# Kernel tuning notes

Hardware: AMD Instinct MI355X
Metric: run time of the kernel (lower is better)

The kernel has to match this reference:

```python
import jax, jax.numpy as jnp
from jax import lax
import numpy as np


D_MODEL = 2048
BATCH = 4
SEQ = 2048
DEPTH = 4

GRID_W = 64
CTX_LEN = 256
F32 = jnp.float32

N_BRANCH = 4
RMS_EPS = 1e-6
CONV_DIM = 512
CONV_WIDTH = 31
LN_EPS = 1e-5
SSD_HEADS = 12
SSD_HEAD_DIM = 64
SSD_DIM = SSD_HEADS * SSD_HEAD_DIM
SSD_GROUPS = 4
SSD_STATE = 128
SSD_CONV = 5
SSD_CHUNK = 128
SSD_XBC = SSD_DIM + 2 * SSD_GROUPS * SSD_STATE
SSD_IN = SSD_DIM + SSD_XBC + 2 * SSD_HEADS
FOURIER_GROUPS = 4
FOURIER_GROUP_DIM = 128
FOURIER_DIM = FOURIER_GROUPS * FOURIER_GROUP_DIM
RWKV_HEADS = 8
RWKV_HEAD_DIM = 64
RWKV_DIM = RWKV_HEADS * RWKV_HEAD_DIM
DECAY_LORA = 64
ICL_LORA = 64
GATE_LORA = 128
GN_EPS = 64e-5
RWKV_IN = 3 * RWKV_DIM + 2 * DECAY_LORA + ICL_LORA + GATE_LORA
RWKV_OFFSETS = [RWKV_DIM, 2 * RWKV_DIM, 3 * RWKV_DIM, 3 * RWKV_DIM + DECAY_LORA, 3 * RWKV_DIM + 2 * DECAY_LORA, 3 * RWKV_DIM + 2 * DECAY_LORA + ICL_LORA]
REC_IN = SSD_IN + RWKV_IN
IN_OFFSETS = [SSD_IN, REC_IN, REC_IN + 2 * CONV_DIM, REC_IN + 2 * CONV_DIM + FOURIER_DIM]
IN_DIM = REC_IN + 2 * CONV_DIM + FOURIER_DIM + N_BRANCH * D_MODEL
D_FF = 4 * D_MODEL


def rms_norm(v, g):
    vf = v.astype(F32)
    y = vf * lax.rsqrt(jnp.mean(vf * vf, axis=-1, keepdims=True) + RMS_EPS)
    return (y * g.astype(F32)).astype(v.dtype)


def layer_norm(v, g, b, eps):
    vf = v.astype(F32)
    mu = jnp.mean(vf, axis=-1, keepdims=True)
    var = jnp.mean(jnp.square(vf - mu), axis=-1, keepdims=True)
    return ((vf - mu) * lax.rsqrt(var + eps) * g.astype(F32) + b.astype(F32)).astype(v.dtype)


def _flip(t):
    return jnp.flip(t, axis=1)


def dwconv1d(v, w, bias):
    k, ch = w.shape
    y = lax.conv_general_dilated(v, w.astype(v.dtype)[:, None, :], (1,), [((k - 1) // 2, k // 2)],
                                 dimension_numbers=('NWC', 'WIO', 'NWC'), feature_group_count=ch)
    return y + bias.astype(v.dtype)


def token_shift(v):
    z = jnp.zeros_like(v[:, :1])
    prev = jnp.concatenate([z, v[:, :-1]], axis=1)
    nxt = jnp.concatenate([v[:, 1:], z], axis=1)
    return 0.5 * (prev + nxt) - v


def to_cols(t, rows):
    b, l, ch = t.shape
    return t.reshape(b, rows, GRID_W, ch).transpose(0, 2, 1, 3).reshape(b, l, ch)


def to_rows(t, rows):
    b, l, ch = t.shape
    return t.reshape(b, GRID_W, rows, ch).transpose(0, 2, 1, 3).reshape(b, l, ch)


def segsum(a):
    t = a.shape[-1]
    cs = jnp.cumsum(a, axis=-1)
    diff = cs[..., :, None] - cs[..., None, :]
    return jnp.where(jnp.tril(jnp.ones((t, t), dtype=bool)), diff, -jnp.inf)


def ssd_scan(xs, dt, A, Bm, Cm, h0, need_y):
    b, l, nh, p = xs.shape
    g, n = Bm.shape[2], Bm.shape[3]
    r = nh // g
    c, q = l // SSD_CHUNK, SSD_CHUNK
    xd = (xs * dt[..., None]).reshape(b, c, q, g, r, p)
    a = (dt * A).reshape(b, c, q, g, r)
    a_cs = jnp.cumsum(a, axis=2)
    Bc = Bm.reshape(b, c, q, g, n)
    decay_s = jnp.exp(a_cs[:, :, -1:] - a_cs)
    states = jnp.einsum('bcsgn,bcsgrp->bcgrpn', Bc, xd * decay_s[..., None])
    states = jnp.concatenate([h0.reshape(b, 1, g, r, p, n), states], axis=1)
    chunk_tot = jnp.pad(a_cs[:, :, -1], ((0, 0), (1, 0), (0, 0), (0, 0))).transpose(0, 2, 3, 1)
    decay_c = jnp.exp(segsum(chunk_tot))
    states = jnp.einsum('bgrzc,bcgrpn->bzgrpn', decay_c, states)
    final = states[:, -1].reshape(b, nh, p, n)
    if not need_y:
        return None, final
    Cc = Cm.reshape(b, c, q, g, n)
    L = jnp.exp(segsum(a.transpose(0, 3, 4, 1, 2)))
    CB = jnp.einsum('bclgn,bcsgn->bgcls', Cc, Bc)
    y_diag = jnp.einsum('bgrcls,bcsgrp->bclgrp', CB[:, :, None] * L, xd)
    y_off = jnp.einsum('bclgn,bcgrpn->bclgrp', Cc, states[:, :-1]) * jnp.exp(a_cs)[..., None]
    return (y_diag + y_off).reshape(b, l, nh, p), final


def ssd_branch(u, uc, ctx_out, conv_w, conv_b, A_log, dt_bias, D_skip, norm_g, w_out):
    A = -jnp.exp(A_log.astype(F32))
    dtb = dt_bias.astype(F32)
    Dsk = D_skip.astype(F32)[:, None]

    def prep(v):
        b, l, _ = v.shape
        z, xbc, dt = jnp.split(v, [SSD_DIM, SSD_DIM + SSD_XBC], axis=-1)
        xbc = jax.nn.silu(dwconv1d(xbc, conv_w, conv_b)).astype(F32)
        xs, Bm, Cm = jnp.split(xbc, [SSD_DIM, SSD_DIM + SSD_GROUPS * SSD_STATE], axis=-1)
        xs = xs.reshape(b, l, SSD_HEADS, SSD_HEAD_DIM)
        Bm = Bm.reshape(b, l, SSD_GROUPS, SSD_STATE)
        Cm = Cm.reshape(b, l, SSD_GROUPS, SSD_STATE)
        dt = jax.nn.softplus(dt.astype(F32).reshape(b, l, 2, SSD_HEADS) + dtb)
        return z, xs, Bm, Cm, dt

    def run(v, h0f, h0b, need_y):
        z, xs, Bm, Cm, dt = prep(v)
        yf, sf = ssd_scan(xs, dt[:, :, 0], A[0], Bm, Cm, h0f, need_y)
        yb, sb = ssd_scan(_flip(xs), _flip(dt[:, :, 1]), A[1], _flip(Bm), _flip(Cm), h0b, need_y)
        if not need_y:
            return None, sf, sb
        y = yf + _flip(yb) + Dsk * xs
        y = y.reshape(z.shape).astype(z.dtype) * jax.nn.silu(z)
        return rms_norm(y, norm_g) @ w_out, sf, sb

    h0 = jnp.zeros((u.shape[0], SSD_HEADS, SSD_HEAD_DIM, SSD_STATE), F32)
    yc, sf, sb = run(uc, h0, h0, ctx_out)
    y, _, _ = run(u, sf, sb, True)
    return y, yc


def rwkv7_scan(r, w, k, v, kk, ka, S0, readout):
    def step(S, inp):
        r_t, w_t, k_t, v_t, kk_t, ka_t = inp
        sa = jnp.einsum('bhvk,bhk->bhv', S, -kk_t)
        S = S * w_t[:, :, None, :] + sa[..., None] * ka_t[:, :, None, :] + v_t[..., None] * k_t[:, :, None, :]
        y = jnp.einsum('bhvk,bhk->bhv', S, r_t) if readout else None
        return S, y
    seq = tuple(jnp.moveaxis(t, 1, 0) for t in (r, w, k, v, kk, ka))
    S, ys = lax.scan(step, S0, seq)
    return (jnp.moveaxis(ys, 0, 1) if readout else None), S


def rwkv_branch(u, uc, rows, ctx_out, mu, w0, w2, a0, a2, g2, k_k, k_a, r_k, ln_g, ln_b, w_out):
    def prep(v):
        b, l, _ = v.shape
        v = v + token_shift(v) * mu
        r, k, vv, wf, wb, al, gl = jnp.split(v, RWKV_OFFSETS, axis=-1)
        heads = lambda t: t.astype(F32).reshape(b, l, RWKV_HEADS, RWKV_HEAD_DIM)

        def decay(lo, d):
            wl = -jax.nn.softplus(-(w0[d] + jnp.tanh(lo) @ w2[d])) - 0.5
            return heads(jnp.exp(-jnp.exp(wl.astype(F32))))
        a = jax.nn.sigmoid(a0 + al @ a2)
        kk = heads(k * k_k)
        kk = kk * lax.rsqrt(jnp.sum(kk * kk, axis=-1, keepdims=True) + 1e-12)
        kmod = heads(k * (1 + (a - 1) * k_a))
        g = jax.nn.sigmoid(gl) @ g2
        return heads(r), decay(wf, 0), decay(wb, 1), kmod, heads(vv), kk, kk * heads(a), g

    def run(v, S0f, S0b, need_y):
        b, l, _ = v.shape
        r, wf, wb, k, vv, kk, ka, g = prep(v)
        yf, Sf = rwkv7_scan(r, wf, k, vv, kk, ka, S0f, need_y)
        yb, Sb = rwkv7_scan(*(_flip(t) for t in (r, wb, k, vv, kk, ka)), S0b, need_y)
        if not need_y:
            return None, Sf, Sb
        y = yf + _flip(yb)
        m = jnp.mean(y, axis=-1, keepdims=True)
        var = jnp.mean(jnp.square(y - m), axis=-1, keepdims=True)
        y = ((y - m) * lax.rsqrt(var + GN_EPS)).reshape(b, l, RWKV_DIM) * ln_g + ln_b
        bonus = (jnp.sum(r * k * r_k, axis=-1, keepdims=True) * vv).reshape(b, l, RWKV_DIM)
        return ((y + bonus) * g).astype(v.dtype), Sf, Sb

    S0 = jnp.zeros((u.shape[0], RWKV_HEADS, RWKV_HEAD_DIM, RWKV_HEAD_DIM), F32)
    oc, Sf, Sb = run(uc, S0, S0, ctx_out)
    o, _, _ = run(to_cols(u, rows), Sf, Sb, True)
    y = to_rows(o, rows) @ w_out
    yc = oc @ w_out if ctx_out else None
    return y, yc


def conformer_branch(u, seg, conv_w, conv_b, ln_g, ln_b, w_out):
    b, l, _ = u.shape
    val, gate = jnp.split(u, 2, axis=-1)
    v = (val * jax.nn.sigmoid(gate)).reshape(-1, seg, CONV_DIM)
    v = dwconv1d(v, conv_w, conv_b).reshape(b, l, CONV_DIM)
    v = layer_norm(v, ln_g, ln_b, LN_EPS)
    return jax.nn.silu(v) @ w_out


def fourier_branch(u, w_out):
    b, l, _ = u.shape
    uf = u.astype(F32).reshape(b, l, FOURIER_GROUPS, FOURIER_GROUP_DIM)
    y = jnp.fft.fftn(uf, axes=(1, 3), norm='ortho').real
    return y.reshape(b, l, FOURIER_DIM).astype(u.dtype) @ w_out


def gated_merge(gate_pre, branches, w_o):
    b, l, _ = gate_pre.shape
    gates = jax.nn.sigmoid(gate_pre).reshape(b, l, N_BRANCH, D_MODEL)
    m = gates[:, :, 0] * branches[0]
    for i in range(1, N_BRANCH):
        m = m + gates[:, :, i] * branches[i]
    return m @ w_o


def hybrid_mixer(h, hc, rows, ctx_out, w_in, conv_p, ssd_p, fourier_out, rwkv_p, w_o):
    u = h @ w_in
    uc = hc @ (w_in if ctx_out else w_in[:, :REC_IN])
    u_ssd, u_rwkv, u_conv, u_fft, u_gate = jnp.split(u, IN_OFFSETS, axis=-1)
    uc_ssd, uc_rwkv = uc[..., :SSD_IN], uc[..., SSD_IN:REC_IN]
    p_ssd, pc_ssd = ssd_branch(u_ssd, uc_ssd, ctx_out, *ssd_p)
    p_rwkv, pc_rwkv = rwkv_branch(u_rwkv, uc_rwkv, rows, ctx_out, *rwkv_p)
    p_conv = conformer_branch(u_conv, GRID_W, *conv_p)
    p_fft = fourier_branch(u_fft, fourier_out)
    y = gated_merge(u_gate, (p_conv, p_ssd, p_fft, p_rwkv), w_o)
    if not ctx_out:
        return y, None
# ... rest of the reference not shown
```

## Files before the change

### kernel.hip

```cpp
#include <hip/hip_runtime.h>
#include <cstdio>
#include <cstdint>
namespace pg8 {
#define PG8_LAS __attribute__((address_space(3)))
typedef unsigned short bf16_t;
typedef short bf16x8 __attribute__((ext_vector_type(8)));
typedef float f32x4 __attribute__((ext_vector_type(4)));
typedef unsigned u32x4 __attribute__((ext_vector_type(4)));
constexpr int BM = 256, BK = 64, HALF = 128, HTB = HALF * BK * 2  , STAGE_BYTES = 8 * HTB, NXCD = 8, WGM = 8;

__host__ __device__ __forceinline__ int lds_byte(int r, int c) { const int st = (r >> 4) * 2 + (c >> 5), rr = r & 15, cc = c & 31, ob = rr * 64 + cc * 2; return st * 1024 + (ob ^ (((ob >> 9) & 1) << 5)); }
__host__ __device__ __forceinline__ void stage_rc(int b, int& R, int& C) { const int st = b / 1024, sb = b % 1024, swz = sb ^ (((sb >> 9) & 1) << 5); R = (st >> 1) * 16 + swz / 64; C = (st & 1) * 32 + (swz % 64) / 2; }
__host__ __device__ __forceinline__ int perm32(int rho) { const int n = rho >> 4, i = rho & 15; return 8 * (i >> 2) + 4 * n + (i & 3); }

struct Unit { int pm, pn, kind; };
struct Gemm { const bf16_t* A; const bf16_t* Bt; int M, N, K; };

struct StaticOrder {
    int nM, nN, nwg, G, c;
    __host__ __device__ void init(int M, int N, int G_, int c_) { nM = M / BM; nN = N / BM; nwg = nM * nN; G = G_; c = c_; }
    __host__ __device__ bool next(int i, Unit& u) const {
        const long L = (long)i * G + c; if (L >= nwg) return false;
        int wgid = (int)L; { const int q = nwg / NXCD, r = nwg % NXCD, xcd = wgid % NXCD, off = wgid / NXCD; wgid = (xcd < r ? xcd * (q + 1) : r * (q + 1) + (xcd - r) * q) + off; }
        const int nig = WGM * nN, gid = wgid / nig, fm = gid * WGM, gsz = (nM - fm) < WGM ? (nM - fm) : WGM;
// ... 297 lines not shown
constexpr size_t OFF_W = 20 * MiB, W_LAYER = 139 * MiB;
constexpr size_t WO_IN = 0, WO_FFT = 54 * MiB, WO_CAT = 58 * MiB  , WO_O = 67 * MiB, WO_UP = 75 * MiB, WO_DN = 107 * MiB;
constexpr size_t OFF_X = 576 * MiB;
constexpr size_t OFF_H = 648 * MiB;
constexpr size_t OFF_U = 684 * MiB;
constexpr size_t OFF_HB = OFF_U;
constexpr size_t OFF_MISC = 927 * MiB;
constexpr size_t OFF_VTL = 945 * MiB;
constexpr size_t OFF_VTC = 961 * MiB;
constexpr size_t OFF_ACAT = 963 * MiB;
constexpr int AC_CONV = 0, AC_SSD = 512, AC_FFT = 1280, AC_RWKV = 1792, ACW = 2304;
constexpr size_t OFF_XBC = 1004 * MiB;
constexpr size_t OFF_DTA = 1036 * MiB;
constexpr size_t OFF_YSSD = 1038 * MiB;
constexpr size_t OFF_RW = 1092 * MiB, RW_ARR = 18 * MiB;
constexpr size_t OFF_RSC = 1254 * MiB;
constexpr size_t OFF_YRW = 1255 * MiB;
constexpr size_t OFF_MBUF = 1291 * MiB;
constexpr size_t OFF_M = 1363 * MiB;
constexpr size_t OFF_Y = 1399 * MiB;
constexpr size_t OFF_WLT = 1471 * MiB;
constexpr size_t OFF_YC = 1473 * MiB;
constexpr size_t WS_END = 1537 * MiB;
constexpr int CW_Q = 8192;
constexpr int CW_BAR = 4096;
constexpr int RING_BYTES = 131072, MISC_OFF = RING_BYTES + 320, LDS_BYTES = 147456;

__device__ __forceinline__ float bf2f(unsigned short b) { return __uint_as_float((unsigned)b << 16); }
__device__ __forceinline__ float bflo(unsigned u) { return __uint_as_float(u << 16); }
__device__ __forceinline__ float bfhi(unsigned u) { return __uint_as_float(u & 0xffff0000u); }
// ... 249 lines not shown
            const unsigned og = xb_add(&bar[XB_TOP], 1u);
            const unsigned tg = og / nx;
            if (og + 1u == (tg + 1u) * nx) xb_add(&bar[XB_TOPGEN], 1u);
            else XB_SPIN(xb_ld(&bar[XB_TOPGEN]) == tg, bar);
            __builtin_amdgcn_fence(__ATOMIC_ACQUIRE, "agent");
            xb_add(&bar[XB_XGEN(b.x)], 1u);
            asm volatile("s_waitcnt vmcnt(0)" ::: "memory");
        } else {
            XB_SPIN(xb_ld(&bar[XB_XGEN(b.x)]) == gen, bar);
            __builtin_amdgcn_fence(__ATOMIC_ACQUIRE, "agent");
            asm volatile("s_waitcnt vmcnt(0)" ::: "memory");
        }
    }
    __syncthreads();
}

typedef short bf16x8 __attribute__((ext_vector_type(8)));
constexpr int RP_PITCH = 516, ACT_PITCH = 328;
__device__ __forceinline__ void rwkv_prep_item(KArgs a, int l, int item, LAS unsigned char* lds, int tid, int lane, int wave) {
    unsigned char* ws = a->ws;
    const bf16* U = (const bf16*)(ws + OFF_U); const float* MISC = (const float*)(ws + OFF_MISC);
    const int b = item / 144, j0 = (item % 144) * 16; const bool isctx = j0 < LCTX;
    LAS float* RP = (LAS float*)lds;
    LAS float* KP = RP + 16 * RP_PITCH; LAS float* VP = KP + 16 * RP_PITCH;
    LAS bf16* ACT = (LAS bf16*)(lds + 3 * 16 * RP_PITCH * 4);
    const float* mu = a->in[I_RMU] + l * 1856;
    for (int idx = tid; idx < 16 * 192; idx += NTHR) { const int i = idx / 192, c8 = idx % 192, jj = j0 + i;
        const bool hp = isctx ? (jj - 1 >= 0) : (jj - 1 >= LCTX), hn = isctx ? (jj + 1 < LCTX) : (jj + 1 < RJ);
        const v4u c = *(const v4u*)(U + (size_t)rwkv_tok(b, jj) * NU + URKV + c8 * 8);
        v4u p = (v4u){0u, 0u, 0u, 0u}, n = p;
// ... 23 lines not shown
        for (int nt = 0; nt < 4; ++nt) acc[o][nt] = (f32x4){0.f, 0.f, 0.f, 0.f};
    {
        const bf16* WLT = (const bf16*)(ws + OFF_WLT) + (size_t)l * 512 * 320 + (size_t)(64 * wave + fr) * 320 + fq * 8;
#pragma unroll
        for (int ks = 0; ks < 10; ++ks) { const int o = ks < 2 ? 0 : (ks < 4 ? 1 : (ks < 6 ? 2 : 3));
            const bf16x8 af = *(const LAS bf16x8*)(ACT + fr * ACT_PITCH + ks * 32 + fq * 8);
#pragma unroll
            for (int nt = 0; nt < 4; ++nt) { const bf16x8 bf = *(const bf16x8*)(WLT + (size_t)nt * 16 * 320 + ks * 32);
                acc[o][nt] = __builtin_amdgcn_mfma_f32_16x16x32_bf16(af, bf, acc[o][nt], 0, 0, 0); } }
    }
    float* RW = (float*)(ws + OFF_RW); constexpr size_t AS = RW_ARR / 4; float* RSC = (float*)(ws + OFF_RSC);
    float w0f[4], w0b[4], a0c[4], kkc[4], kac[4], rkc[4];
#pragma unroll
    for (int nt = 0; nt < 4; ++nt) { const int c = 64 * wave + 16 * nt + fr; w0f[nt] = a->in[I_RW0][(l * 2 + 0) * 512 + c]; w0b[nt] = a->in[I_RW0][(l * 2 + 1) * 512 + c]; a0c[nt] = a->in[I_RA0][l * 512 + c];
        kkc[nt] = a->in[I_RKK][l * 512 + c]; kac[nt] = a->in[I_RKA][l * 512 + c]; rkc[nt] = a->in[I_RRK][l * 512 + c]; }
#pragma unroll
    for (int i = 0; i < 4; ++i) { const int tok = 4 * fq + i; const size_t R = (size_t)b * RJ + j0 + tok;
        float r[4], k[4], v[4], av[4], kkv[4]; float ss = 0.f;
#pragma unroll
        for (int nt = 0; nt < 4; ++nt) { const int c = 64 * wave + 16 * nt + fr; r[nt] = RP[tok * RP_PITCH + c]; k[nt] = KP[tok * RP_PITCH + c]; v[nt] = VP[tok * RP_PITCH + c];
            av[nt] = sigmoidf_(a0c[nt] + acc[2][nt][i]); kkv[nt] = k[nt] * kkc[nt]; ss += kkv[nt] * kkv[nt]; }
        const float rn = rsqrtf(row16_sum(ss) + 1e-12f);
        float c1 = 0.f, c2 = 0.f, bon = 0.f;
#pragma unroll
        for (int nt = 0; nt < 4; ++nt) { const int c = 64 * wave + 16 * nt + fr;
            const float wf = __expf(-__expf(-softplusf_(-(w0f[nt] + acc[0][nt][i])) - 0.5f)), wb = __expf(-__expf(-softplusf_(-(w0b[nt] + acc[1][nt][i])) - 0.5f));
            const float kk = kkv[nt] * rn, kmod = k[nt] * (1.f + (av[nt] - 1.f) * kac[nt]), ka = kk * av[nt];
            c1 += ka * r[nt]; c2 += kmod * r[nt]; bon += r[nt] * kmod * rkc[nt];
            float* o = RW + R * 512 + c;
            o[0 * AS] = wf; o[1 * AS] = wf * r[nt]; o[2 * AS] = wb; o[3 * AS] = wb * r[nt]; o[4 * AS] = kmod; o[5 * AS] = -kk; o[6 * AS] = ka; o[7 * AS] = v[nt]; o[8 * AS] = acc[3][nt][i]; }
        c1 = row16_sum(c1); c2 = row16_sum(c2); bon = row16_sum(bon);
        if (fr == 0) { RSC[R * 8 + h] = c1; RSC[(size_t)TT * 8 + R * 8 + h] = c2; RSC[(size_t)2 * TT * 8 + R * 8 + h] = bon; }
    }
    __syncthreads();
}
__device__ __forceinline__ void ssd_prep_item(KArgs a, int l, int item, int tid) {
    unsigned char* ws = a->ws; const bf16* U = (const bf16*)(ws + OFF_U); const float* MISC = (const float*)(ws + OFF_MISC);
    bf16* XBC = (bf16*)(ws + OFF_XBC); float* DTA = (float*)(ws + OFF_DTA);
    const int t0 = item * 16;
    const int seq_lo = t0 < TLAT ? (t0 & ~(LSEQ - 1)) : TLAT + ((t0 - TLAT) & ~(LCTX - 1)), seq_hi = seq_lo + (t0 < TLAT ? LSEQ : LCTX);
    for (int cp = tid; cp < 896; cp += NTHR) {
        float w0[5], w1[5];
#pragma unroll
        for (int j = 0; j < 5; ++j) { const f32x2 w = *(const f32x2*)(a->in[I_SCW] + (size_t)(l * 5 + j) * 1792 + 2 * cp); w0[j] = w.x; w1[j] = w.y; }
        const f32x2 bb = *(const f32x2*)(a->in[I_SCB] + l * 1792 + 2 * cp);
        float i0[20], i1[20];
#pragma unroll
        for (int r = 0; r < 20; ++r) { const int row = t0 - 2 + r; unsigned u = 0u; if (row >= seq_lo && row < seq_hi) u = *(const unsigned*)(U + (size_t)row * NU + UXBC + 2 * cp); i0[r] = bflo(u); i1[r] = bfhi(u); }
// ... 84 lines not shown
        float s = (ya.x + ya.y + ya.z + ya.w) + (yb.x + yb.y + yb.z + yb.w);
        s = sum8(s);
        const float mean = s * (1.f / 64.f); ya = ya - mean; yb = yb - mean;
        float q = (ya.x * ya.x + ya.y * ya.y + ya.z * ya.z + ya.w * ya.w) + (yb.x * yb.x + yb.y * yb.y + yb.z * yb.z + yb.w * yb.w);
        q = sum8(q);
        const float rs = rsqrtf(q * (1.f / 64.f) + 64e-5f);
        const f32x4 lg0 = *(const f32x4*)(a->in[I_RLNG] + l * 512 + c0), lg1 = *(const f32x4*)(a->in[I_RLNG] + l * 512 + c0 + 4), lb0 = *(const f32x4*)(a->in[I_RLNB] + l * 512 + c0), lb1 = *(const f32x4*)(a->in[I_RLNB] + l * 512 + c0 + 4);
        const float bon = RSC[(size_t)2 * TT * 8 + R * 8 + h];
        const f32x4 v0 = *(const f32x4*)(RW + 7 * AS + R * 512 + c0), v1 = *(const f32x4*)(RW + 7 * AS + R * 512 + c0 + 4), g0 = *(const f32x4*)(RW + 8 * AS + R * 512 + c0), g1 = *(const f32x4*)(RW + 8 * AS + R * 512 + c0 + 4);
        const f32x4 o0 = (ya * rs * lg0 + lb0 + bon * v0) * g0, o1 = (yb * rs * lg1 + lb1 + bon * v1) * g1;
        *(v4u*)(AR + (size_t)row * ACW + c0) = (v4u){pk2(o0.x, o0.y), pk2(o0.z, o0.w), pk2(o1.x, o1.y), pk2(o1.z, o1.w)};
    }
}

__device__ __forceinline__ size_t rwkv_row(int b, int dir, int pos) { const int j = dir ? (pos < LCTX ? (LCTX - 1 - pos) : (RJ + LCTX - 1 - pos)) : pos; return (size_t)b * RJ + j; }
constexpr int RWS_BUF = 45568, RWS_V = 40960, RWS_C = 45056, RWS_CH = 32;
__device__ __forceinline__ void rwkv_scan_fast(KArgs a, int idx, LAS unsigned char* lds, int tid, int lane, int wave) {
    unsigned char* ws = a->ws; const float* RW = (const float*)(ws + OFF_RW); constexpr size_t AS = RW_ARR / 4; const float* RSC = (const float*)(ws + OFF_RSC);
    const int combo = idx >> 1, half = idx & 1, b = combo >> 4, dir = (combo >> 3) & 1, h = combo & 7, v0 = half * 32;
    float* Yo = (float*)(ws + OFF_YRW) + (size_t)dir * TT * 512;
    const float* arr0 = RW + (dir ? 2 : 0) * AS; const float* arr1 = RW + (dir ? 3 : 1) * AS;
    const int ls = tid >> 4, lc4 = tid & 15;
    f32x4 pre[5]; f32x4 prev = (f32x4){0.f, 0.f, 0.f, 0.f}; float prec = 0.f;
    auto issue = [&](int chunk) {
        const size_t R = rwkv_row(b, dir, chunk * RWS_CH + ls); const size_t o = R * 512 + h * 64 + lc4 * 4;
        pre[0] = *(const f32x4*)(arr0 + o); pre[1] = *(const f32x4*)(arr1 + o); pre[2] = *(const f32x4*)(RW + 4 * AS + o); pre[3] = *(const f32x4*)(RW + 5 * AS + o); pre[4] = *(const f32x4*)(RW + 6 * AS + o);
        if (tid < 256) { const size_t R2 = rwkv_row(b, dir, chunk * RWS_CH + (tid >> 3)); prev = *(const f32x4*)(RW + 7 * AS + R2 * 512 + h * 64 + v0 + (tid & 7) * 4); }
        else if (tid < 320) { const int t2 = tid - 256; const size_t R2 = rwkv_row(b, dir, chunk * RWS_CH + (t2 >> 1)); prec = RSC[(size_t)(t2 & 1) * TT * 8 + R2 * 8 + h]; }
    };
    auto commit = [&](int buf) {
        LAS unsigned char* B = lds + buf * RWS_BUF;
#pragma unroll
        for (int i = 0; i < 5; ++i) *(LAS f32x4*)(B + i * 8192 + ls * 256 + lc4 * 16) = pre[i];
        if (tid < 256) *(LAS f32x4*)(B + RWS_V + (tid >> 3) * 128 + (tid & 7) * 16) = prev;
        else if (tid < 320) *(LAS float*)(B + RWS_C + (tid - 256) * 4) = prec;
    };
    f32x4 S0 = (f32x4){0.f, 0.f, 0.f, 0.f}, S1 = S0;
    const int rl = (wave & 3) * 8 + (lane >> 3), q = lane & 7;
    LAS float* ybuf = (LAS float*)(lds + 2 * RWS_BUF);
    issue(0); commit(0); __syncthreads();
    constexpr int NCH = RJ / RWS_CH;
    struct RwOp { f32x4 w0, w1, r0, r1, k0, k1, n0, n1, a0, a1; float vv; f32x2 cc; };
    for (int ch = 0; ch < NCH; ++ch) {
        if (ch + 1 < NCH) issue(ch + 1);
        if (wave < 4) {
            const LAS unsigned char* B = lds + (ch & 1) * RWS_BUF; const LAS unsigned char* p0 = B + q * 32; const LAS unsigned char* pv = B + RWS_V + rl * 4;
            LAS float* yb = ((q == 0) ? (ybuf + (ch & 1) * 1024) : (ybuf + 2048)) + rl;
            auto ldop = [&](int s) { RwOp o; const LAS unsigned char* p = p0 + s * 256;
                o.w0 = *(const LAS f32x4*)(p); o.w1 = *(const LAS f32x4*)(p + 16); o.r0 = *(const LAS f32x4*)(p + 8192); o.r1 = *(const LAS f32x4*)(p + 8192 + 16);
                o.k0 = *(const LAS f32x4*)(p + 16384); o.k1 = *(const LAS f32x4*)(p + 16384 + 16); o.n0 = *(const LAS f32x4*)(p + 24576); o.n1 = *(const LAS f32x4*)(p + 24576 + 16);
                o.a0 = *(const LAS f32x4*)(p + 32768); o.a1 = *(const LAS f32x4*)(p + 32768 + 16);
                o.vv = *(const LAS float*)(pv + s * 128); o.cc = *(const LAS f32x2*)(B + RWS_C + s * 8); return o; };
            RwOp cur = ldop(0), nx1 = ldop(1);
#pragma unroll
            for (int s = 0; s < RWS_CH; ++s) {
                RwOp nx2 = nx1; if (s + 2 < RWS_CH) nx2 = ldop(s + 2);
                asm volatile("" ::: "memory");
                const f32x4 t0 = S0 * cur.n0 + S1 * cur.n1, t1 = S0 * cur.r0 + S1 * cur.r1;
                float sa = (t0.x + t0.y) + (t0.z + t0.w), pp = (t1.x + t1.y) + (t1.z + t1.w);
                sa = dpp_add<0xB1>(sa); pp = dpp_add<0xB1>(pp); sa = dpp_add<0x4E>(sa); pp = dpp_add<0x4E>(pp); sa = dpp_add<0x141>(sa); pp = dpp_add<0x141>(pp);
                S0 = S0 * cur.w0 + (sa * cur.a0 + cur.vv * cur.k0); S1 = S1 * cur.w1 + (sa * cur.a1 + cur.vv * cur.k1);
                const float y = pp + sa * cur.cc.x + cur.vv * cur.cc.y;
                yb[s * 32] = y;
                cur = nx1; nx1 = nx2;
            }
        } else if (ch > 0) {
            const int t2 = tid - 256, s = t2 >> 3, r4 = t2 & 7; const size_t R = rwkv_row(b, dir, (ch - 1) * RWS_CH + s);
            *(f32x4*)(Yo + R * 512 + h * 64 + v0 + r4 * 4) = *(const LAS f32x4*)(ybuf + ((ch - 1) & 1) * 1024 + s * 32 + r4 * 4);
        }
        if (ch + 1 < NCH) commit((ch + 1) & 1);
        __syncthreads();
    }
    if (wave >= 4) { const int t2 = tid - 256, s = t2 >> 3, r4 = t2 & 7; const size_t R = rwkv_row(b, dir, (NCH - 1) * RWS_CH + s);
        *(f32x4*)(Yo + R * 512 + h * 64 + v0 + r4 * 4) = *(const LAS f32x4*)(ybuf + ((NCH - 1) & 1) * 1024 + s * 32 + r4 * 4); }
    __syncthreads();
}

constexpr int SS_CM = 0, SS_BM = 17408, SS_BST = 34816, SS_XT = 53248, SS_MX = 62464, SS_HB = 71680, SS_CS = 89088, SS_DT = 89344;
__device__ __forceinline__ float bfe(const v4u& v, int i) { const unsigned u = (i < 2) ? v.x : (i < 4) ? v.y : (i < 6) ? v.z : v.w; return (i & 1) ? bfhi(u) : bflo(u); }
__device__ __forceinline__ unsigned short bfraw(const v4u& v, int i) { const unsigned u = (i < 2) ? v.x : (i < 4) ? v.y : (i < 6) ? v.z : v.w; return (unsigned short)((i & 1) ? (u >> 16) : (u & 0xffffu)); }
__device__ __forceinline__ void ssd_scan_fast(KArgs a, int idx, LAS unsigned char* lds, int tid, int lane, int wave) {
    unsigned char* ws = a->ws; const bf16* XBC = (const bf16*)(ws + OFF_XBC); const float* DTA = (const float*)(ws + OFF_DTA);
    const int b = idx / 24, dir = (idx % 24) / 12, h = idx % 12, g = h / 3, q = dir * 12 + h;
    float* Yo = (float*)(ws + OFF_YSSD) + (size_t)dir * TT * 768;
    LAS bf16* Cm = (LAS bf16*)(lds + SS_CM); LAS bf16* Bm = (LAS bf16*)(lds + SS_BM); LAS bf16* BsT = (LAS bf16*)(lds + SS_BST); LAS bf16* XT = (LAS bf16*)(lds + SS_XT);
    LAS bf16* Mx = (LAS bf16*)(lds + SS_MX); LAS bf16* Hb = (LAS bf16*)(lds + SS_HB); LAS float* CS = (LAS float*)(lds + SS_CS); LAS float* DTV = (LAS float*)(lds + SS_DT);
    const int fr = lane & 15, fq = lane >> 4, ss = tid & 63, sc = tid >> 6, tl = wave >> 1, wh = wave & 1;
    { unsigned z = 0u; asm volatile("" : "+v"(z)); for (int i = tid; i < 17408 / 16; i += NTHR) *(LAS v4u*)(lds + SS_HB + i * 16) = (v4u){z, z, z, z}; }
    f32x4 hacc[4];
#pragma unroll
// ... 61 lines not shown

constexpr int NPH = 2 + 10 * DEPTH;
#ifndef PROBE_MASK
#define PROBE_MASK 0
#endif
#ifndef PROBE_P0
#define PROBE_P0 0
#endif
#ifndef PROBE_SUB
#define PROBE_SUB 0
#endif
#ifndef PROBE_REPS
#define PROBE_REPS 3
#endif
#define REPS(k) (((PROBE_MASK >> (k)) & 1) ? PROBE_REPS : 1)
constexpr int GATE_LATE = 17;
constexpr int GATE_X = 256;
#ifndef MK_ONE_LAUNCH
#define MK_ONE_LAUNCH 1
#endif

__global__ void __launch_bounds__(NTHR, 2) fwd(Args a_unused) {
    extern __shared__ __attribute__((aligned(16))) unsigned char lds_raw[];
    LAS unsigned char* lds = (LAS unsigned char*)lds_raw;
    const int bid0 = blockIdx.x, G0 = gridDim.x, wave0 = __builtin_amdgcn_readfirstlane(threadIdx.x >> 6);
#define PH_BG int bid = bid0, G = G0; asm volatile("" : "+s"(bid), "+s"(G));
    volatile LAS unsigned* MISCW = (volatile LAS unsigned*)(lds + MISC_OFF);
    if (threadIdx.x < 32) MISCW[threadIdx.x] = 0u;
    __syncthreads();
    const int ph_lo = kargs()->ph_lo, ph_hi = kargs()->ph_hi;
    const bool multi = (ph_hi - ph_lo) > 1;
    XcdBarrier bar; bar.bar = (unsigned*)(kargs()->ws + OFF_CTL) + CW_BAR; bar.x = 0; bar.st = nullptr; bar.wv = wave0;
// ... 42 lines not shown
                    const int it = (int)qslot[0];
                    __syncthreads();
                    if (it >= 576 + 288 + 576) break;
                    int ln_i = lane; asm volatile("" : "+v"(ln_i)); const int tid_i = wave * 64 + ln_i;
                    if (it < 576) rwkv_prep_item(a, l, it, lds, tid_i, ln_i, wave);
                    else if (it < 576 + 288) conv_item(a, l, it - 576, lds, tid_i, ln_i, wave);
                    else ssd_prep_item(a, l, it - 576 - 288, tid_i);
                }
            }
        }
        if (rep + 1 < REPS(1)) xcd_barrier(bar); }
        SEAM(pb + 1);
        for (int rep = 0; rep < REPS(2); ++rep) {
        if (IN(pb + 2)) { PH_LOCALS PH_IDS
            __syncthreads();
            if (bid < 128) { if (rep == 0 || PROBE_SUB == 0) rwkv_scan_fast(a, bid, lds, tid, lane, wave); }
            else {
                if (bid < 224) { if (rep == 0 || PROBE_SUB == 1) ssd_scan_fast(a, bid - 128, lds, tid, lane, wave); }
                __syncthreads();
                if (rep == 0 || PROBE_SUB == 2) {
                pg8::Sched2 S; S.A0 = (const char*)Hb; S.B0 = (const char*)(wl + WO_IN); S.A1 = S.A0; S.B1 = S.B0; S.tstep = (size_t)256 * DM * 2; S.ntk = DM / 64;
                S.t0.init(TT / 256, GATE_LATE); S.t1.init(0, 0); S.pn_off0 = NU / 256 - GATE_LATE;
                if (bid >= 224) { S.G = 32; S.c = bid - 224; S.first = 0; S.limit = GATE_X; } else { S.G = 96; S.c = bid - 128; S.first = GATE_X; S.limit = 36 * GATE_LATE; }
                pg8::EpiIn2 E{pg8::EpiInproj{(bf16*)(ws + OFF_U), (float*)(ws + OFF_MISC), NU}, pg8::EpiBf{0, (bf16*)(ws + OFF_VTL), (bf16*)(ws + OFF_VTC)}};
                pg8::gemm_phase<pg8::EpiIn2, pg8::Sched2, true, true>(lds, DM, S, E, wave0); }
            }
        }
        if (rep + 1 < REPS(2)) xcd_barrier(bar); }
        SEAM(pb + 2);
        for (int rep = 0; rep < REPS(3); ++rep) {
        if (IN(pb + 3)) { PH_BG post_phase(kargs(), l, bid, G, wave0); }
        if (rep + 1 < REPS(3)) xcd_barrier(bar); }
        SEAM(pb + 3);
        for (int rep = 0; rep < REPS(4); ++rep) {
        if (IN(pb + 4)) { PH_LOCALS
            __syncthreads();
            pg8::Sched2 S; S.A0 = (const char*)(ws + OFF_ACAT); S.B0 = (const char*)(wl + WO_CAT); S.A1 = S.A0; S.B1 = S.B0; S.tstep = (size_t)256 * ACW * 2; S.ntk = ACW / 64;
            S.t0.init(lastl ? TLAT / 256 : TT / 256, DM / 256); S.t1.init(0, 0); S.G = G; S.c = bid;
            pg8::EpiChain E{(const bf16*)(ws + OFF_U) + UGATE, NU, (bf16*)(ws + OFF_M)};
            pg8::gemm_phase<pg8::EpiChain, pg8::Sched2, true, true>(lds, ACW, S, E, wave0);
        }
// ... 68 lines not shown
```

Before: 8.259 ms.

## Replace sequential RWKV scan with chunked MFMA-based scan and rebalance phase work

The RWKV bidirectional state recurrence moves from a token-by-token fp32 scan to a chunkwise form with 16-token chunks. The per-token scan data is replaced by precomputed per-chunk bf16 operator images (decay-scaled keys, triangular intra-chunk matrices, inverse-triangular solve) built in the prep phase. The scan then runs 144 chunk steps of 16x16x16 MFMAs per (batch, dir, head) using 64 blocks instead of 128. The freed blocks take a larger share of the overlapped input-projection GEMM, with the gate split constants retuned. This adds prep work and bf16 rounding of the recurrent state, which risks accuracy.

```diff
diff --git a/kernel.hip b/kernel.hip
--- a/kernel.hip
+++ b/kernel.hip
@@ -335,6 +335,7 @@
 constexpr size_t OFF_DTA = 1036 * MiB;
 constexpr size_t OFF_YSSD = 1038 * MiB;
 constexpr size_t OFF_RW = 1092 * MiB, RW_ARR = 18 * MiB;
+constexpr size_t OFF_RCH = OFF_RW;
 constexpr size_t OFF_RSC = 1254 * MiB;
 constexpr size_t OFF_YRW = 1255 * MiB;
 constexpr size_t OFF_MBUF = 1291 * MiB;
@@ -614,6 +615,8 @@
     }
     __syncthreads();
 }
+
+constexpr int RCH_NT = 0, RCH_RT = 2048, RCH_KST = 4096, RCH_TT = 4608, RCH_ART = 5120, RCH_KRT = 5632, RCH_VM = 6144, RCH_APT = 8192, RCH_KPT = 10240, RCH_GC = 12288, RCH_BYTES = 12544;
 
 typedef short bf16x8 __attribute__((ext_vector_type(8)));
 constexpr int RP_PITCH = 516, ACT_PITCH = 328;
@@ -667,24 +670,94 @@
 #pragma unroll
     for (int nt = 0; nt < 4; ++nt) { const int c = 64 * wave + 16 * nt + fr; w0f[nt] = a->in[I_RW0][(l * 2 + 0) * 512 + c]; w0b[nt] = a->in[I_RW0][(l * 2 + 1) * 512 + c]; a0c[nt] = a->in[I_RA0][l * 512 + c];
         kkc[nt] = a->in[I_RKK][l * 512 + c]; kac[nt] = a->in[I_RKA][l * 512 + c]; rkc[nt] = a->in[I_RRK][l * 512 + c]; }
+    float Wd[2][4][4], Rr[4][4], Km[4][4], Nn[4][4], Ka[4][4], Vv[4][4];
 #pragma unroll
     for (int i = 0; i < 4; ++i) { const int tok = 4 * fq + i; const size_t R = (size_t)b * RJ + j0 + tok;
-        float r[4], k[4], v[4], av[4], kkv[4]; float ss = 0.f;
-#pragma unroll
-        for (int nt = 0; nt < 4; ++nt) { const int c = 64 * wave + 16 * nt + fr; r[nt] = RP[tok * RP_PITCH + c]; k[nt] = KP[tok * RP_PITCH + c]; v[nt] = VP[tok * RP_PITCH + c];
+        float k[4], av[4], kkv[4]; float ss = 0.f;
+#pragma unroll
+        for (int nt = 0; nt < 4; ++nt) { const int c = 64 * wave + 16 * nt + fr; Rr[i][nt] = RP[tok * RP_PITCH + c]; k[nt] = KP[tok * RP_PITCH + c]; Vv[i][nt] = VP[tok * RP_PITCH + c];
             av[nt] = sigmoidf_(a0c[nt] + acc[2][nt][i]); kkv[nt] = k[nt] * kkc[nt]; ss += kkv[nt] * kkv[nt]; }
         const float rn = rsqrtf(row16_sum(ss) + 1e-12f);
-        float c1 = 0.f, c2 = 0.f, bon = 0.f;
+        float bon = 0.f;
 #pragma unroll
         for (int nt = 0; nt < 4; ++nt) { const int c = 64 * wave + 16 * nt + fr;
-            const float wf = __expf(-__expf(-softplusf_(-(w0f[nt] + acc[0][nt][i])) - 0.5f)), wb = __expf(-__expf(-softplusf_(-(w0b[nt] + acc[1][nt][i])) - 0.5f));
-            const float kk = kkv[nt] * rn, kmod = k[nt] * (1.f + (av[nt] - 1.f) * kac[nt]), ka = kk * av[nt];
-            c1 += ka * r[nt]; c2 += kmod * r[nt]; bon += r[nt] * kmod * rkc[nt];
-            float* o = RW + R * 512 + c;
-            o[0 * AS] = wf; o[1 * AS] = wf * r[nt]; o[2 * AS] = wb; o[3 * AS] = wb * r[nt]; o[4 * AS] = kmod; o[5 * AS] = -kk; o[6 * AS] = ka; o[7 * AS] = v[nt]; o[8 * AS] = acc[3][nt][i]; }
-        c1 = row16_sum(c1); c2 = row16_sum(c2); bon = row16_sum(bon);
-        if (fr == 0) { RSC[R * 8 + h] = c1; RSC[(size_t)TT * 8 + R * 8 + h] = c2; RSC[(size_t)2 * TT * 8 + R * 8 + h] = bon; }
-    }
+            Wd[0][i][nt] = __expf(-__expf(-softplusf_(-(w0f[nt] + acc[0][nt][i])) - 0.5f)); Wd[1][i][nt] = __expf(-__expf(-softplusf_(-(w0b[nt] + acc[1][nt][i])) - 0.5f));
+            const float kk = kkv[nt] * rn; Km[i][nt] = k[nt] * (1.f + (av[nt] - 1.f) * kac[nt]); Ka[i][nt] = kk * av[nt]; Nn[i][nt] = -kk;
+            bon += Rr[i][nt] * Km[i][nt] * rkc[nt];
+            float* o = RW + R * 512 + c; o[7 * AS] = Vv[i][nt]; o[8 * AS] = acc[3][nt][i]; }
+        bon = row16_sum(bon);
+        if (fr == 0) RSC[(size_t)2 * TT * 8 + R * 8 + h] = bon;
+    }
+    __syncthreads();
+    LAS unsigned char* wl_ = lds + wave * 14336;
+    LAS bf16* NTl = (LAS bf16*)wl_; LAS bf16* RTl = NTl + 16 * 68; LAS bf16* ATl = RTl + 16 * 68; LAS bf16* KTl = ATl + 16 * 68;
+    LAS float* ASl = (LAS float*)(wl_ + 8704);
+    LAS float* TTl = (LAS float*)(wl_ + 11264);
+    typedef short bf16x4 __attribute__((ext_vector_type(4)));
+#pragma unroll
+    for (int d = 0; d < 2; ++d) {
+        const int cidx = d ? (isctx ? (240 - j0) / 16 : (2544 - j0) / 16) : j0 / 16;
+        unsigned char* img = ws + OFF_RCH + ((size_t)((b * 2 + d) * 8 + h) * 144 + cidx) * RCH_BYTES;
+        const int laneD = d ? ((3 - fq) * 16 + fr) : lane;
+#pragma unroll
+        for (int nt = 0; nt < 4; ++nt) {
+            float gam[4], gpv[4], G, E;
+            if (d == 0) { gam[0] = Wd[0][0][nt]; gam[1] = gam[0] * Wd[0][1][nt]; gam[2] = gam[1] * Wd[0][2][nt]; gam[3] = gam[2] * Wd[0][3][nt]; G = gam[3];
+                const float g1 = __int_as_float(__builtin_amdgcn_ds_bpermute((lane - 16) << 2, __float_as_int(G))), g2 = __int_as_float(__builtin_amdgcn_ds_bpermute((lane - 32) << 2, __float_as_int(G))), g3 = __int_as_float(__builtin_amdgcn_ds_bpermute((lane - 48) << 2, __float_as_int(G)));
+                E = (fq >= 1 ? g1 : 1.f) * (fq >= 2 ? g2 : 1.f) * (fq >= 3 ? g3 : 1.f);
+                gpv[0] = E; gpv[1] = E * gam[0]; gpv[2] = E * gam[1]; gpv[3] = E * gam[2];
+#pragma unroll
+                for (int i = 0; i < 4; ++i) gam[i] *= E; }
+            else { gam[3] = Wd[1][3][nt]; gam[2] = gam[3] * Wd[1][2][nt]; gam[1] = gam[2] * Wd[1][1][nt]; gam[0] = gam[1] * Wd[1][0][nt]; G = gam[0];
+                const float g1 = __int_as_float(__builtin_amdgcn_ds_bpermute((lane + 16) << 2, __float_as_int(G))), g2 = __int_as_float(__builtin_amdgcn_ds_bpermute((lane + 32) << 2, __float_as_int(G))), g3 = __int_as_float(__builtin_amdgcn_ds_bpermute((lane + 48) << 2, __float_as_int(G)));
+                E = (fq <= 2 ? g1 : 1.f) * (fq <= 1 ? g2 : 1.f) * (fq <= 0 ? g3 : 1.f);
+                gpv[3] = E; gpv[2] = E * gam[3]; gpv[1] = E * gam[2]; gpv[0] = E * gam[1];
+#pragma unroll
+                for (int i = 0; i < 4; ++i) gam[i] *= E; }
+            float tot = G * __int_as_float(__builtin_amdgcn_ds_bpermute((lane ^ 16) << 2, __float_as_int(G)));
+            tot = tot * __int_as_float(__builtin_amdgcn_ds_bpermute((lane ^ 32) << 2, __float_as_int(tot)));
+            float ap[4], kp[4];
+#pragma unroll
+            for (int i = 0; i < 4; ++i) { const int td = d ? 15 - (4 * fq + i) : 4 * fq + i; const float ig = 1.f / gam[i];
+                const float at_ = Ka[i][nt] * ig, kt_ = Km[i][nt] * ig; ap[i] = at_ * tot; kp[i] = kt_ * tot;
+                NTl[td * 68 + 16 * nt + fr] = (bf16)f2bf(gpv[i] * Nn[i][nt]); RTl[td * 68 + 16 * nt + fr] = (bf16)f2bf(gam[i] * Rr[i][nt]);
+                ATl[td * 68 + 16 * nt + fr] = (bf16)f2bf(at_); KTl[td * 68 + 16 * nt + fr] = (bf16)f2bf(kt_); }
+            v2u pa, pk, pv;
+            if (d == 0) { pa = (v2u){pk2(ap[0], ap[1]), pk2(ap[2], ap[3])}; pk = (v2u){pk2(kp[0], kp[1]), pk2(kp[2], kp[3])}; pv = (v2u){pk2(Vv[0][nt], Vv[1][nt]), pk2(Vv[2][nt], Vv[3][nt])}; }
+            else { pa = (v2u){pk2(ap[3], ap[2]), pk2(ap[1], ap[0])}; pk = (v2u){pk2(kp[3], kp[2]), pk2(kp[1], kp[0])}; pv = (v2u){pk2(Vv[3][nt], Vv[2][nt]), pk2(Vv[1][nt], Vv[0][nt])}; }
+            *(v2u*)(img + RCH_APT + nt * 512 + laneD * 8) = pa; *(v2u*)(img + RCH_KPT + nt * 512 + laneD * 8) = pk; *(v2u*)(img + RCH_VM + nt * 512 + laneD * 8) = pv;
+            if (fq == 0) *(float*)(img + RCH_GC + (16 * nt + fr) * 4) = tot;
+        }
+        LDS_WAIT();
+#pragma unroll
+        for (int kt = 0; kt < 4; ++kt) { *(v2u*)(img + RCH_NT + kt * 512 + lane * 8) = *(const LAS v2u*)(NTl + fr * 68 + 16 * kt + 4 * fq); *(v2u*)(img + RCH_RT + kt * 512 + lane * 8) = *(const LAS v2u*)(RTl + fr * 68 + 16 * kt + 4 * fq); }
+        f32x4 cAs = (f32x4){0.f, 0.f, 0.f, 0.f}, cKs = cAs, cAr = cAs, cKr = cAs;
+#pragma unroll
+        for (int sk = 0; sk < 4; ++sk) { const bf16x4 aA = *(const LAS bf16x4*)(ATl + fr * 68 + 16 * sk + 4 * fq), aK = *(const LAS bf16x4*)(KTl + fr * 68 + 16 * sk + 4 * fq);
+            const bf16x4 bN = *(const LAS bf16x4*)(NTl + fr * 68 + 16 * sk + 4 * fq), bR = *(const LAS bf16x4*)(RTl + fr * 68 + 16 * sk + 4 * fq);
+            cAs = __builtin_amdgcn_mfma_f32_16x16x16bf16_1k(aA, bN, cAs, 0, 0, 0); cKs = __builtin_amdgcn_mfma_f32_16x16x16bf16_1k(aK, bN, cKs, 0, 0, 0);
+            cAr = __builtin_amdgcn_mfma_f32_16x16x16bf16_1k(aA, bR, cAr, 0, 0, 0); cKr = __builtin_amdgcn_mfma_f32_16x16x16bf16_1k(aK, bR, cKr, 0, 0, 0); }
+#pragma unroll
+        for (int j = 0; j < 4; ++j) { const int ii = 4 * fq + j; if (!(ii < fr)) { cAs[j] = 0.f; cKs[j] = 0.f; } if (!(ii <= fr)) { cAr[j] = 0.f; cKr[j] = 0.f; } }
+        *(v2u*)(img + RCH_KST + lane * 8) = (v2u){pk2(cKs[0], cKs[1]), pk2(cKs[2], cKs[3])}; *(v2u*)(img + RCH_ART + lane * 8) = (v2u){pk2(cAr[0], cAr[1]), pk2(cAr[2], cAr[3])};
+        *(v2u*)(img + RCH_KRT + lane * 8) = (v2u){pk2(cKr[0], cKr[1]), pk2(cKr[2], cKr[3])};
+        *(LAS f32x4*)(ASl + (d * 16 + fr) * 20 + 4 * fq) = cAs;
+        LDS_WAIT();
+    }
+    if (lane < 32) { const int d = lane >> 4, irow = lane & 15; float Tc[16];
+#pragma unroll
+        for (int t = 0; t < 16; ++t) { float x = (irow == t) ? 1.f : 0.f;
+#pragma unroll
+            for (int j4 = 0; j4 < (t + 3) / 4; ++j4) { const f32x4 av = *(const LAS f32x4*)(ASl + (d * 16 + t) * 20 + 4 * j4);
+#pragma unroll
+                for (int e = 0; e < 4; ++e) if (4 * j4 + e < t) x += Tc[4 * j4 + e] * av[e]; }
+            Tc[t] = x; TTl[(d * 16 + t) * 20 + irow] = x; } }
+    LDS_WAIT();
+#pragma unroll
+    for (int d = 0; d < 2; ++d) { const int cidx = d ? (isctx ? (240 - j0) / 16 : (2544 - j0) / 16) : j0 / 16;
+        unsigned char* img = ws + OFF_RCH + ((size_t)((b * 2 + d) * 8 + h) * 144 + cidx) * RCH_BYTES;
+        const f32x4 tv = *(const LAS f32x4*)(TTl + (d * 16 + fr) * 20 + 4 * fq);
+        *(v2u*)(img + RCH_TT + lane * 8) = (v2u){pk2(tv[0], tv[1]), pk2(tv[2], tv[3])}; }
     __syncthreads();
 }
 __device__ __forceinline__ void ssd_prep_item(KArgs a, int l, int item, int tid) {
@@ -799,66 +872,46 @@
 }
 
 __device__ __forceinline__ size_t rwkv_row(int b, int dir, int pos) { const int j = dir ? (pos < LCTX ? (LCTX - 1 - pos) : (RJ + LCTX - 1 - pos)) : pos; return (size_t)b * RJ + j; }
-constexpr int RWS_BUF = 45568, RWS_V = 40960, RWS_C = 45056, RWS_CH = 32;
-__device__ __forceinline__ void rwkv_scan_fast(KArgs a, int idx, LAS unsigned char* lds, int tid, int lane, int wave) {
-    unsigned char* ws = a->ws; const float* RW = (const float*)(ws + OFF_RW); constexpr size_t AS = RW_ARR / 4; const float* RSC = (const float*)(ws + OFF_RSC);
-    const int combo = idx >> 1, half = idx & 1, b = combo >> 4, dir = (combo >> 3) & 1, h = combo & 7, v0 = half * 32;
+struct RchOps { v2u nt[4], rt[4], kst, tt, art, krt, vm, apt[4], kpt[4]; f32x4 gc[4]; };
+__device__ __forceinline__ void rwkv_scan_chunk(KArgs a, int idx, int lane, int wave) {
+    if (wave >= 4) return;
+    typedef short bf16x4 __attribute__((ext_vector_type(4)));
+    unsigned char* ws = a->ws;
+    const int b = idx >> 4, dir = (idx >> 3) & 1, h = idx & 7, fr = lane & 15, fq = lane >> 4;
     float* Yo = (float*)(ws + OFF_YRW) + (size_t)dir * TT * 512;
-    const float* arr0 = RW + (dir ? 2 : 0) * AS; const float* arr1 = RW + (dir ? 3 : 1) * AS;
-    const int ls = tid >> 4, lc4 = tid & 15;
-    f32x4 pre[5]; f32x4 prev = (f32x4){0.f, 0.f, 0.f, 0.f}; float prec = 0.f;
-    auto issue = [&](int chunk) {
-        const size_t R = rwkv_row(b, dir, chunk * RWS_CH + ls); const size_t o = R * 512 + h * 64 + lc4 * 4;
-        pre[0] = *(const f32x4*)(arr0 + o); pre[1] = *(const f32x4*)(arr1 + o); pre[2] = *(const f32x4*)(RW + 4 * AS + o); pre[3] = *(const f32x4*)(RW + 5 * AS + o); pre[4] = *(const f32x4*)(RW + 6 * AS + o);
-        if (tid < 256) { const size_t R2 = rwkv_row(b, dir, chunk * RWS_CH + (tid >> 3)); prev = *(const f32x4*)(RW + 7 * AS + R2 * 512 + h * 64 + v0 + (tid & 7) * 4); }
-        else if (tid < 320) { const int t2 = tid - 256; const size_t R2 = rwkv_row(b, dir, chunk * RWS_CH + (t2 >> 1)); prec = RSC[(size_t)(t2 & 1) * TT * 8 + R2 * 8 + h]; }
-    };
-    auto commit = [&](int buf) {
-        LAS unsigned char* B = lds + buf * RWS_BUF;
-#pragma unroll
-        for (int i = 0; i < 5; ++i) *(LAS f32x4*)(B + i * 8192 + ls * 256 + lc4 * 16) = pre[i];
-        if (tid < 256) *(LAS f32x4*)(B + RWS_V + (tid >> 3) * 128 + (tid & 7) * 16) = prev;
-        else if (tid < 320) *(LAS float*)(B + RWS_C + (tid - 256) * 4) = prec;
-    };
-    f32x4 S0 = (f32x4){0.f, 0.f, 0.f, 0.f}, S1 = S0;
-    const int rl = (wave & 3) * 8 + (lane >> 3), q = lane & 7;
-    LAS float* ybuf = (LAS float*)(lds + 2 * RWS_BUF);
-    issue(0); commit(0); __syncthreads();
-    constexpr int NCH = RJ / RWS_CH;
-    struct RwOp { f32x4 w0, w1, r0, r1, k0, k1, n0, n1, a0, a1; float vv; f32x2 cc; };
-    for (int ch = 0; ch < NCH; ++ch) {
-        if (ch + 1 < NCH) issue(ch + 1);
-        if (wave < 4) {
-            const LAS unsigned char* B = lds + (ch & 1) * RWS_BUF; const LAS unsigned char* p0 = B + q * 32; const LAS unsigned char* pv = B + RWS_V + rl * 4;
-            LAS float* yb = ((q == 0) ? (ybuf + (ch & 1) * 1024) : (ybuf + 2048)) + rl;
-            auto ldop = [&](int s) { RwOp o; const LAS unsigned char* p = p0 + s * 256;
-                o.w0 = *(const LAS f32x4*)(p); o.w1 = *(const LAS f32x4*)(p + 16); o.r0 = *(const LAS f32x4*)(p + 8192); o.r1 = *(const LAS f32x4*)(p + 8192 + 16);
-                o.k0 = *(const LAS f32x4*)(p + 16384); o.k1 = *(const LAS f32x4*)(p + 16384 + 16); o.n0 = *(const LAS f32x4*)(p + 24576); o.n1 = *(const LAS f32x4*)(p + 24576 + 16);
-                o.a0 = *(const LAS f32x4*)(p + 32768); o.a1 = *(const LAS f32x4*)(p + 32768 + 16);
-                o.vv = *(const LAS float*)(pv + s * 128); o.cc = *(const LAS f32x2*)(B + RWS_C + s * 8); return o; };
-            RwOp cur = ldop(0), nx1 = ldop(1);
-#pragma unroll
-            for (int s = 0; s < RWS_CH; ++s) {
-                RwOp nx2 = nx1; if (s + 2 < RWS_CH) nx2 = ldop(s + 2);
-                asm volatile("" ::: "memory");
-                const f32x4 t0 = S0 * cur.n0 + S1 * cur.n1, t1 = S0 * cur.r0 + S1 * cur.r1;
-                float sa = (t0.x + t0.y) + (t0.z + t0.w), pp = (t1.x + t1.y) + (t1.z + t1.w);
-                sa = dpp_add<0xB1>(sa); pp = dpp_add<0xB1>(pp); sa = dpp_add<0x4E>(sa); pp = dpp_add<0x4E>(pp); sa = dpp_add<0x141>(sa); pp = dpp_add<0x141>(pp);
-                S0 = S0 * cur.w0 + (sa * cur.a0 + cur.vv * cur.k0); S1 = S1 * cur.w1 + (sa * cur.a1 + cur.vv * cur.k1);
-                const float y = pp + sa * cur.cc.x + cur.vv * cur.cc.y;
-                yb[s * 32] = y;
-                cur = nx1; nx1 = nx2;
-            }
-        } else if (ch > 0) {
-            const int t2 = tid - 256, s = t2 >> 3, r4 = t2 & 7; const size_t R = rwkv_row(b, dir, (ch - 1) * RWS_CH + s);
-            *(f32x4*)(Yo + R * 512 + h * 64 + v0 + r4 * 4) = *(const LAS f32x4*)(ybuf + ((ch - 1) & 1) * 1024 + s * 32 + r4 * 4);
-        }
-        if (ch + 1 < NCH) commit((ch + 1) & 1);
-        __syncthreads();
-    }
-    if (wave >= 4) { const int t2 = tid - 256, s = t2 >> 3, r4 = t2 & 7; const size_t R = rwkv_row(b, dir, (NCH - 1) * RWS_CH + s);
-        *(f32x4*)(Yo + R * 512 + h * 64 + v0 + r4 * 4) = *(const LAS f32x4*)(ybuf + ((NCH - 1) & 1) * 1024 + s * 32 + r4 * 4); }
-    __syncthreads();
+    const unsigned char* base = ws + OFF_RCH + (size_t)((b * 2 + dir) * 8 + h) * 144 * RCH_BYTES;
+    auto ld = [&](int c) { RchOps o; const unsigned char* p = base + (size_t)c * RCH_BYTES + lane * 8;
+#pragma unroll
+        for (int kt = 0; kt < 4; ++kt) { o.nt[kt] = *(const v2u*)(p + RCH_NT + kt * 512); o.rt[kt] = *(const v2u*)(p + RCH_RT + kt * 512); o.apt[kt] = *(const v2u*)(p + RCH_APT + kt * 512); o.kpt[kt] = *(const v2u*)(p + RCH_KPT + kt * 512);
+            o.gc[kt] = *(const f32x4*)(base + (size_t)c * RCH_BYTES + RCH_GC + (16 * kt + 4 * fq) * 4); }
+        o.kst = *(const v2u*)(p + RCH_KST); o.tt = *(const v2u*)(p + RCH_TT); o.art = *(const v2u*)(p + RCH_ART); o.krt = *(const v2u*)(p + RCH_KRT); o.vm = *(const v2u*)(p + RCH_VM + wave * 512); return o; };
+#define MF16(A_, B_, C_) __builtin_amdgcn_mfma_f32_16x16x16bf16_1k(__builtin_bit_cast(bf16x4, A_), __builtin_bit_cast(bf16x4, B_), C_, 0, 0, 0)
+    f32x4 S[4];
+#pragma unroll
+    for (int kt = 0; kt < 4; ++kt) S[kt] = (f32x4){0.f, 0.f, 0.f, 0.f};
+    RchOps cur = ld(0), nx1 = ld(1);
+    for (int c = 0; c < 144; ++c) {
+        RchOps nx2 = nx1; if (c + 2 < 144) nx2 = ld(c + 2);
+        v2u Sb[4];
+#pragma unroll
+        for (int kt = 0; kt < 4; ++kt) Sb[kt] = (v2u){pk2(S[kt][0], S[kt][1]), pk2(S[kt][2], S[kt][3])};
+        f32x4 rhs = (f32x4){0.f, 0.f, 0.f, 0.f}, y = rhs;
+#pragma unroll
+        for (int kt = 0; kt < 4; ++kt) rhs = MF16(cur.nt[kt], Sb[kt], rhs);
+        rhs = MF16(cur.kst, cur.vm, rhs);
+        const v2u rb = (v2u){pk2(rhs[0], rhs[1]), pk2(rhs[2], rhs[3])};
+        const f32x4 u = MF16(cur.tt, rb, ((f32x4){0.f, 0.f, 0.f, 0.f}));
+        const v2u ub = (v2u){pk2(u[0], u[1]), pk2(u[2], u[3])};
+#pragma unroll
+        for (int kt = 0; kt < 4; ++kt) { S[kt] = S[kt] * cur.gc[kt]; S[kt] = MF16(cur.apt[kt], ub, S[kt]); S[kt] = MF16(cur.kpt[kt], cur.vm, S[kt]); }
+#pragma unroll
+        for (int kt = 0; kt < 4; ++kt) y = MF16(cur.rt[kt], Sb[kt], y);
+        y = MF16(cur.art, ub, y); y = MF16(cur.krt, cur.vm, y);
+#pragma unroll
+        for (int j = 0; j < 4; ++j) { const size_t R = rwkv_row(b, dir, c * 16 + 4 * fq + j); Yo[R * 512 + h * 64 + 16 * wave + fr] = y[j]; }
+        cur = nx1; nx1 = nx2;
+    }
+#undef MF16
 }
 
 constexpr int SS_CM = 0, SS_BM = 17408, SS_BST = 34816, SS_XT = 53248, SS_MX = 62464, SS_HB = 71680, SS_CS = 89088, SS_DT = 89344;
@@ -950,8 +1003,8 @@
 #define PROBE_REPS 3
 #endif
 #define REPS(k) (((PROBE_MASK >> (k)) & 1) ? PROBE_REPS : 1)
-constexpr int GATE_LATE = 17;
-constexpr int GATE_X = 256;
+constexpr int GATE_LATE = 32;
+constexpr int GATE_X = 672, GATE_Z = 320;
 #ifndef MK_ONE_LAUNCH
 #define MK_ONE_LAUNCH 1
 #endif
@@ -1024,17 +1077,17 @@
         for (int rep = 0; rep < REPS(2); ++rep) {
         if (IN(pb + 2)) { PH_LOCALS PH_IDS
             __syncthreads();
-            if (bid < 128) { if (rep == 0 || PROBE_SUB == 0) rwkv_scan_fast(a, bid, lds, tid, lane, wave); }
-            else {
-                if (bid < 224) { if (rep == 0 || PROBE_SUB == 1) ssd_scan_fast(a, bid - 128, lds, tid, lane, wave); }
-                __syncthreads();
-                if (rep == 0 || PROBE_SUB == 2) {
+            if (bid < 64) { if (rep == 0 || PROBE_SUB == 0) rwkv_scan_chunk(a, bid, lane, wave); }
+            else if (bid < 160) { if (rep == 0 || PROBE_SUB == 1) ssd_scan_fast(a, bid - 64, lds, tid, lane, wave); }
+            __syncthreads();
+            if (rep == 0 || PROBE_SUB == 2) {
                 pg8::Sched2 S; S.A0 = (const char*)Hb; S.B0 = (const char*)(wl + WO_IN); S.A1 = S.A0; S.B1 = S.B0; S.tstep = (size_t)256 * DM * 2; S.ntk = DM / 64;
                 S.t0.init(TT / 256, GATE_LATE); S.t1.init(0, 0); S.pn_off0 = NU / 256 - GATE_LATE;
-                if (bid >= 224) { S.G = 32; S.c = bid - 224; S.first = 0; S.limit = GATE_X; } else { S.G = 96; S.c = bid - 128; S.first = GATE_X; S.limit = 36 * GATE_LATE; }
+                if (bid >= 160) { S.G = 96; S.c = bid - 160; S.first = 0; S.limit = GATE_X; }
+                else if (bid < 64) { S.G = 64; S.c = bid; S.first = GATE_X; S.limit = GATE_X + GATE_Z; }
+                else { S.G = 96; S.c = bid - 64; S.first = GATE_X + GATE_Z; S.limit = 36 * GATE_LATE; }
                 pg8::EpiIn2 E{pg8::EpiInproj{(bf16*)(ws + OFF_U), (float*)(ws + OFF_MISC), NU}, pg8::EpiBf{0, (bf16*)(ws + OFF_VTL), (bf16*)(ws + OFF_VTC)}};
                 pg8::gemm_phase<pg8::EpiIn2, pg8::Sched2, true, true>(lds, DM, S, E, wave0); }
-            }
         }
         if (rep + 1 < REPS(2)) xcd_barrier(bar); }
         SEAM(pb + 2);
```

After: 8.005 ms. 3.1% less time.
